# Kernel optimization log

Hardware: AMD Instinct MI355X
Metric: run time of the kernel (lower is better)

Reference implementation:

```python
import jax, jax.numpy as jnp
from jax import lax

D_MODEL = 1024
BATCH = 2
SEQ = 8192
DEPTH = 4
DEC_BATCH = 128
DEC_SEQ = 1
PAST_LEN = 8192

N_MIXERS = 3
N_LAYERS_A = (DEPTH + 2) // 3
N_LAYERS_B = (DEPTH + 1) // 3
N_LAYERS_C = DEPTH // 3
NORM_EPS = 1e-6
LN_EPS = 1e-5

A_EXPAND = 2
D_A = A_EXPAND * D_MODEL
CHUNK = 128
A_GROUPS = 4

HEAD_DIM = 64
N_HEADS = D_MODEL // HEAD_DIM
N_KV_HEADS = N_HEADS // 8
Q_PER_KV = N_HEADS // N_KV_HEADS
WINDOW = 128
ROPE_THETA = 10000.0

D_RNN = D_MODEL
C_BLOCKS = 4
C_BLOCK_W = D_RNN // C_BLOCKS
CONV_W = 4
LRU_C = 8.0


def rms_norm(x, g):
    xf = x.astype(jnp.float32)
    y = xf * lax.rsqrt(jnp.mean(xf * xf, axis=-1, keepdims=True) + NORM_EPS)
    return (y * g.astype(jnp.float32)).astype(x.dtype)


def layer_norm(x, g, b):
    xf = x.astype(jnp.float32)
    mu = jnp.mean(xf, axis=-1, keepdims=True)
    var = jnp.mean(jnp.square(xf - mu), axis=-1, keepdims=True)
    y = (xf - mu) * lax.rsqrt(var + LN_EPS)
    return (y * g.astype(jnp.float32) + b.astype(jnp.float32)).astype(x.dtype)


def rope(x, pos):
    half = HEAD_DIM // 2
    inv_freq = ROPE_THETA ** (-jnp.arange(half, dtype=jnp.float32) / half)
    ang = pos.astype(jnp.float32)[:, None] * inv_freq[None, :]
    cos = jnp.cos(ang)[:, None, :]
    sin = jnp.sin(ang)[:, None, :]
    xf = x.astype(jnp.float32)
    x1, x2 = xf[..., :half], xf[..., half:]
    return jnp.concatenate([x1 * cos - x2 * sin, x2 * cos + x1 * sin], axis=-1).astype(x.dtype)


def sink_softmax(scores, mask, sinks):
    s = jnp.where(mask, scores.astype(jnp.float32), -jnp.inf)
    sink = sinks.astype(jnp.float32)[..., None, None]
    m = jnp.maximum(jnp.max(s, axis=-1, keepdims=True), sink)
    e = jnp.exp(s - m)
    return e / (jnp.sum(e, axis=-1, keepdims=True) + jnp.exp(sink - m))


def mixer_a(h, w_in, ln_g, ln_b, w_s, b_s, w_out):
    bsz, t_len, _ = h.shape
    u, v, g = jnp.split(h @ w_in, 3, axis=-1)
    u = jax.nn.gelu(u)
    v = layer_norm(jax.nn.gelu(v), ln_g, ln_b)
    n_chunks = -(-t_len // CHUNK)
    pad = n_chunks * CHUNK - t_len
    vc = jnp.pad(v, ((0, 0), (0, pad), (0, 0))).reshape(bsz, n_chunks, CHUNK, A_GROUPS, D_A // A_GROUPS)
    causal = jnp.tril(jnp.ones((CHUNK, CHUNK), dtype=bool))
    ws = jnp.where(causal[None], w_s, 0.0)
    mixed = jnp.einsum('gts,bnsgc->bntgc', ws, vc) + b_s.T[None, None, :, :, None]
    mixed = mixed.reshape(bsz, n_chunks * CHUNK, D_A)[:, :t_len]
    out = (u * mixed * jax.nn.silu(g)) @ w_out
    return out, v


def project_b(h, w_in):
    bsz, t_len, _ = h.shape
    qd, kd = N_HEADS * HEAD_DIM, N_KV_HEADS * HEAD_DIM
    z = h @ w_in
    q = z[..., :qd].reshape(bsz, t_len, N_HEADS, HEAD_DIM)
    k = z[..., qd:qd + kd].reshape(bsz, t_len, N_KV_HEADS, HEAD_DIM)
    v = z[..., qd + kd:qd + 2 * kd].reshape(bsz, t_len, N_KV_HEADS, HEAD_DIM)
    g = z[..., qd + 2 * kd:]
    return q, k, v, g


def mixer_b_prompt(h, w_in, sinks, w_out):
    bsz, t_len, _ = h.shape
    q, k, v, g = project_b(h, w_in)
    pos = jnp.arange(t_len, dtype=jnp.int32)
    q, k = rope(q, pos), rope(k, pos)
    nb = t_len // WINDOW
    qb = q.reshape(bsz, nb, WINDOW, N_KV_HEADS, Q_PER_KV, HEAD_DIM)
    kb = k.reshape(bsz, nb, WINDOW, N_KV_HEADS, HEAD_DIM)
    vb = v.reshape(bsz, nb, WINDOW, N_KV_HEADS, HEAD_DIM)
    prev = lambda a: jnp.pad(a, ((0, 0), (1, 0), (0, 0), (0, 0), (0, 0)))[:, :-1]
    kk = jnp.concatenate([prev(kb), kb], axis=2)
    vv = jnp.concatenate([prev(vb), vb], axis=2)
    scores = jnp.einsum('bnqkgd,bnskd->bnkgqs', qb, kk) * (HEAD_DIM ** -0.5)
    blk = jnp.arange(nb)[:, None, None]
    qpos = blk * WINDOW + jnp.arange(WINDOW)[None, :, None]
    kpos = (blk - 1) * WINDOW + jnp.arange(2 * WINDOW)[None, None, :]
    mask = (kpos <= qpos) & (qpos - kpos <= WINDOW) & (kpos >= 0)
    p = sink_softmax(scores, mask[None, :, None, None], sinks.reshape(N_KV_HEADS, Q_PER_KV))
    o = jnp.einsum('bnkgqs,bnskd->bnqkgd', p.astype(vv.dtype), vv).reshape(bsz, t_len, N_HEADS * HEAD_DIM)
    out = (o * jax.nn.silu(g)) @ w_out
    keep = min(WINDOW, t_len)
    return out, k[:, t_len - keep:], v[:, t_len - keep:]


def mixer_b_sample(h, buf_k, buf_v, w_in, sinks, w_out):
    bsz, t_len, _ = h.shape
    wb = buf_k.shape[1]
    q, k, v, g = project_b(h, w_in)
    qpos = PAST_LEN + jnp.arange(t_len, dtype=jnp.int32)
    q, k = rope(q, qpos), rope(k, qpos)
    kk = jnp.concatenate([buf_k.astype(k.dtype), k], axis=1)
    vv = jnp.concatenate([buf_v.astype(v.dtype), v], axis=1)
    kpos = jnp.concatenate([PAST_LEN - wb + jnp.arange(wb, dtype=jnp.int32), qpos])
    qg = q.reshape(bsz, t_len, N_KV_HEADS, Q_PER_KV, HEAD_DIM)
    scores = jnp.einsum('btkgd,bskd->bkgts', qg, kk) * (HEAD_DIM ** -0.5)
    mask = (kpos[None, :] <= qpos[:, None]) & (qpos[:, None] - kpos[None, :] <= WINDOW)
    p = sink_softmax(scores, mask, sinks.reshape(N_KV_HEADS, Q_PER_KV))
    o = jnp.einsum('bkgts,bskd->btkgd', p.astype(vv.dtype), vv).reshape(bsz, t_len, N_HEADS * HEAD_DIM)
    out = (o * jax.nn.silu(g)) @ w_out
    keep = min(WINDOW, wb + t_len)
    return out, kk[:, wb + t_len - keep:], vv[:, wb + t_len - keep:]


def mixer_c(h, conv_buf, h0, pos, w_in, conv_w, conv_b, w_a, b_a, w_x, b_x, lam, w_out):
    bsz, t_len, _ = h.shape
    xr, g = jnp.split(h @ w_in, 2, axis=-1)
    xpad = jnp.concatenate([conv_buf.astype(xr.dtype), xr], axis=1)
    xc = conv_b + xpad[:, 0:t_len] * conv_w[0]
    for tap in range(1, CONV_W):
        xc = xc + xpad[:, tap:tap + t_len] * conv_w[tap]
    new_conv = xpad[:, t_len:]
    xblk = xc.reshape(bsz, t_len, C_BLOCKS, C_BLOCK_W)
    r = jax.nn.sigmoid(jnp.einsum('btnc,ncd->btnd', xblk, w_a).reshape(bsz, t_len, D_RNN) + b_a)
    i_gate = jax.nn.sigmoid(jnp.einsum('btnc,ncd->btnd', xblk, w_x).reshape(bsz, t_len, D_RNN) + b_x)
    log_a = -LRU_C * r.astype(jnp.float32) * jax.nn.softplus(-lam.astype(jnp.float32))
    a = jnp.exp(log_a)
    mult = jnp.sqrt(-jnp.expm1(2.0 * log_a))
    mult = jnp.where((pos == 0)[None, :, None], 1.0, mult)
    bterm = mult * (i_gate * xc).astype(jnp.float32)
    bterm = bterm.at[:, 0].add(a[:, 0] * h0.astype(jnp.float32))

    def combine(left, right):
        a1, b1 = left
        a2, b2 = right
        return a1 * a2, a2 * b1 + b2

    _, hs = lax.associative_scan(combine, (a, bterm), axis=1)
    out = (hs.astype(h.dtype) * jax.nn.silu(g)) @ w_out
    return out, new_conv, hs[:, -1]


def setup_inputs(seed: int = 0) -> dict:
    key = jax.random.key(seed)
    ks = jax.random.split(key, 32)
    f32 = jnp.float32

    def nrm(k, shape, scale):
        return jax.random.normal(k, shape, f32) * scale

    w_buf = min(WINDOW, PAST_LEN)
    qkvg = 2 * N_HEADS * HEAD_DIM + 2 * N_KV_HEADS * HEAD_DIM
    u = jax.random.uniform(ks[29], (N_LAYERS_C, D_RNN), f32, 0.9, 0.999)
    base = u ** (1.0 / LRU_C)
    c_lam = jnp.log(base) - jnp.log1p(-base)
    return {
        'x_prompt': nrm(ks[0], (BATCH, SEQ, D_MODEL), 1.0),
        'x_sample': nrm(ks[1], (DEC_BATCH, DEC_SEQ, D_MODEL), 1.0),
        'cache_b_k': nrm(ks[2], (N_LAYERS_B, DEC_BATCH, w_buf, N_KV_HEADS, HEAD_DIM), 1.0),
        'cache_b_v': nrm(ks[3], (N_LAYERS_B, DEC_BATCH, w_buf, N_KV_HEADS, HEAD_DIM), 1.0),
        'state_c_conv': nrm(ks[4], (N_LAYERS_C, DEC_BATCH, CONV_W - 1, D_RNN), 1.0),
        'state_c_h': nrm(ks[5], (N_LAYERS_C, DEC_BATCH, D_RNN), 0.5),
        'norm_pre': 1.0 + nrm(ks[6], (DEPTH, D_MODEL), 0.02),
        'norm_post': 1.0 + nrm(ks[7], (DEPTH, D_MODEL), 0.02),
        'a_w_in': nrm(ks[8], (N_LAYERS_A, D_MODEL, 3 * D_A), D_MODEL ** -0.5),
        'a_ln_g': 1.0 + nrm(ks[9], (N_LAYERS_A, D_A), 0.02),
        'a_ln_b': nrm(ks[10], (N_LAYERS_A, D_A), 0.02),
        'a_w_s': nrm(ks[11], (N_LAYERS_A, A_GROUPS, CHUNK, CHUNK), CHUNK ** -0.5),
        'a_b_s': 1.0 + nrm(ks[12], (N_LAYERS_A, A_GROUPS, CHUNK), 0.02),
        'a_w_out': nrm(ks[13], (N_LAYERS_A, D_A, D_MODEL), D_A ** -0.5),
        'b_w_in': nrm(ks[14], (N_LAYERS_B, D_MODEL, qkvg), D_MODEL ** -0.5),
        'b_sinks': nrm(ks[15], (N_LAYERS_B, N_HEADS), 1.0),
        'b_w_out': nrm(ks[16], (N_LAYERS_B, N_HEADS * HEAD_DIM, D_MODEL), (N_HEADS * HEAD_DIM) ** -0.5),
        'c_w_in': nrm(ks[17], (N_LAYERS_C, D_MODEL, 2 * D_RNN), D_MODEL ** -0.5),
        'c_conv_w': nrm(ks[18], (N_LAYERS_C, CONV_W, D_RNN), CONV_W ** -0.5),
        'c_conv_b': nrm(ks[19], (N_LAYERS_C, D_RNN), 0.02),
        'c_w_a': nrm(ks[20], (N_LAYERS_C, C_BLOCKS, C_BLOCK_W, C_BLOCK_W), C_BLOCK_W ** -0.5),
        'c_b_a': nrm(ks[21], (N_LAYERS_C, D_RNN), 0.02),
        'c_w_x': nrm(ks[22], (N_LAYERS_C, C_BLOCKS, C_BLOCK_W, C_BLOCK_W), C_BLOCK_W ** -0.5),
        'c_b_x': nrm(ks[23], (N_LAYERS_C, D_RNN), 0.02),
        'c_lam': c_lam,
        'c_w_out': nrm(ks[24], (N_LAYERS_C, D_RNN, D_MODEL), D_RNN ** -0.5),
    }


def reference(x_prompt, x_sample, cache_b_k, cache_b_v, state_c_conv, state_c_h,
              norm_pre, norm_post,
              a_w_in, a_ln_g, a_ln_b, a_w_s, a_b_s, a_w_out,
              b_w_in, b_sinks, b_w_out,
              c_w_in, c_conv_w, c_conv_b, c_w_a, c_b_a, c_w_x, c_b_x, c_lam, c_w_out):
    xp, xs = x_prompt, x_sample
    pos_p = jnp.arange(xp.shape[1], dtype=jnp.int32)
    pos_s = PAST_LEN + jnp.arange(xs.shape[1], dtype=jnp.int32)
    a_v_s = []
    b_kp, b_vp, b_ks, b_vs = [], [], [], []
    c_cp, c_hp, c_cs, c_hs = [], [], [], []
    for i in range(DEPTH):
        kind, j = i % N_MIXERS, i // N_MIXERS
        hp = rms_norm(xp, norm_pre[i])
        hs = rms_norm(xs, norm_pre[i])
        if kind == 0:
            yp, _ = mixer_a(hp, a_w_in[j], a_ln_g[j], a_ln_b[j], a_w_s[j], a_b_s[j], a_w_out[j])
            ys, vs = mixer_a(hs, a_w_in[j], a_ln_g[j], a_ln_b[j], a_w_s[j], a_b_s[j], a_w_out[j])
            a_v_s.append(vs)
        elif kind == 1:
            yp, kp, vp = mixer_b_prompt(hp, b_w_in[j], b_sinks[j], b_w_out[j])
            ys, ks_, vs_ = mixer_b_sample(hs, cache_b_k[j], cache_b_v[j], b_w_in[j], b_sinks[j], b_w_out[j])
            b_kp.append(kp); b_vp.append(vp); b_ks.append(ks_); b_vs.append(vs_)
# ... rest of the reference not shown
```

## Files before the change

### kernel.hip

```cpp
#include <hip/hip_runtime.h>
#include <hip/hip_cooperative_groups.h>
#include <stdint.h>
#include <stdio.h>
#include <math.h>
namespace cg = cooperative_groups;

#ifndef ONE_LAUNCH
#define ONE_LAUNCH 1
#endif

typedef unsigned short bf16_t;
typedef short bf16x8 __attribute__((ext_vector_type(8)));
typedef float f32x4 __attribute__((ext_vector_type(4)));
typedef unsigned u32x4 __attribute__((ext_vector_type(4)));
typedef unsigned u32x2 __attribute__((ext_vector_type(2)));

constexpr int M_P = 16384, M_S = 128, MT = 16512, D = 1024, SEQ = 8192;
constexpr int NTHREADS = 256;
constexpr int SMEM_BYTES = 65536;

constexpr size_t O_X = 0;
constexpr size_t O_AV = (size_t)MT * D;
constexpr size_t O_BKP = O_AV + 2 * 128 * 2048;
constexpr size_t O_BVP = O_BKP + 2 * 128 * 128;
constexpr size_t O_BKS = O_BVP + 2 * 128 * 128;
constexpr size_t O_BVS = O_BKS + 128 * 128 * 128;
constexpr size_t O_CCP = O_BVS + 128 * 128 * 128;
constexpr size_t O_CHP = O_CCP + 2 * 3 * 1024;
constexpr size_t O_CCS = O_CHP + 2 * 1024;
constexpr size_t O_CHS = O_CCS + 128 * 3 * 1024;
constexpr size_t O_END = O_CHS + 128 * 1024;

constexpr size_t W_A_IN = 0;
constexpr size_t W_A_OUT = W_A_IN + (size_t)2 * 6144 * 1024 * 2;
constexpr size_t W_B_IN = W_A_OUT + (size_t)2 * 1024 * 2048 * 2;
constexpr size_t W_B_OUT = W_B_IN + (size_t)2304 * 1024 * 2;
constexpr size_t W_C_IN = W_B_OUT + (size_t)1024 * 1024 * 2;
constexpr size_t W_C_G = W_C_IN + (size_t)2048 * 1024 * 2;
constexpr size_t W_C_OUT = W_C_G + (size_t)4 * 512 * 256 * 2;
constexpr size_t W_WS_A = W_C_OUT + (size_t)1024 * 1024 * 2;
constexpr size_t W_ROPE = W_WS_A + (size_t)2 * 4 * 128 * 128 * 2;
constexpr size_t W_H = W_ROPE + (size_t)8193 * 64 * 4;
constexpr size_t W_BUF1 = W_H + (size_t)MT * 1024 * 2;
constexpr size_t W_BUF2 = W_BUF1 + (size_t)MT * 2048 * 2;
constexpr size_t W_KB = W_BUF2 + (size_t)MT * 2048 * 2;
constexpr size_t W_STATS = W_KB;
constexpr size_t W_CARRY = W_KB + (size_t)MT * 256 * 2;
constexpr size_t W_YPART = W_CARRY + (size_t)128 * 1024 * 2 * 4;
constexpr size_t W_XB = W_YPART + (size_t)8 * 128 * 1024 * 4;
constexpr size_t W_SP = W_XB + (size_t)MT * 1024 * 2;
constexpr size_t W_END = W_SP + 4096;

struct Params {
    const float* in[26];
    float* out;
    unsigned char* ws;
    int ph_lo, ph_hi;
};

__device__ __forceinline__ unsigned cvt_pk(float lo, float hi) {
    unsigned r;
    asm("v_cvt_pk_bf16_f32 %0, %1, %2" : "=v"(r) : "v"(lo), "v"(hi));
    return r;
}
__device__ __forceinline__ float bf_lo(unsigned u) { return __uint_as_float(u << 16); }
__device__ __forceinline__ float bf_hi(unsigned u) { return __uint_as_float(u & 0xffff0000u); }
__device__ __forceinline__ float bf2f(bf16_t h) { return __uint_as_float(((unsigned)h) << 16); }
__device__ __forceinline__ float sigmoid_f(float x) { return __builtin_amdgcn_rcpf(1.f + __expf(-x)); }
__device__ __forceinline__ float silu_f(float x) { return x * sigmoid_f(x); }
__device__ __forceinline__ float gelu_f(float x) { return x * sigmoid_f(1.5957691216057308f * (x + 0.044715f * x * x * x)); }
__device__ __forceinline__ float gelu_silu(float u, float g) {
    const float eu = __expf(-1.5957691216057308f * (u + 0.044715f * u * u * u)), eg = __expf(-g);
    const float den = (1.f + eu) * (1.f + eg);
    return (u * g) * __builtin_amdgcn_rcpf(den);
}
template <int CTRL> __device__ __forceinline__ float dpp_add(float x) {
    return x + __builtin_bit_cast(float, __builtin_amdgcn_update_dpp(0, __builtin_bit_cast(int, x), CTRL, 0xF, 0xF, true));
}
__device__ __forceinline__ float row16_sum(float x) {
    x = dpp_add<0xB1>(x);
    x = dpp_add<0x4E>(x);
    x = dpp_add<0x141>(x);
    x = dpp_add<0x140>(x);
    return x;
// ... 116 lines not shown
    for (int kt = 0; kt < nk; kt += 2) {
        {
            bf16_t* w = smem + ((kt + 2) & 3) * 8192;
            r2s32(w, tid, st.ra0);
            r2s32(w + 4096, tid, st.rb0);
            const int kn = (kt + 4 < nk ? kt + 4 : nk - 1) * 32;
            g2r32(A, lda, m0, kn, tid, st.ra0);
            g2r32(Bt, ldb, n0, kn, tid, st.rb0);
            ldfrag(smem + ((kt + 1) & 3) * 8192, a1, b1, wr, wc, fr, co);
            mma16<TRANS>(a0, b0, acc);
            __syncthreads();
        }
        {
            bf16_t* w = smem + ((kt + 3) & 3) * 8192;
            r2s32(w, tid, st.ra1);
            r2s32(w + 4096, tid, st.rb1);
            const int kn = (kt + 5 < nk ? kt + 5 : nk - 1) * 32;
            g2r32(A, lda, m0, kn, tid, st.ra1);
            g2r32(Bt, ldb, n0, kn, tid, st.rb1);
            ldfrag(smem + ((kt + 2) & 3) * 8192, a0, b0, wr, wc, fr, co);
            mma16<TRANS>(a1, b1, acc);
            __syncthreads();
        }
    }
    if (has_next) {
        g2r32(An, lda, m0n, 0, tid, st.ra0);
        g2r32(Bn, ldb, n0n, 0, tid, st.rb0);
        g2r32(An, lda, m0n, 32, tid, st.ra1);
        g2r32(Bn, ldb, n0n, 32, tid, st.rb1);
    }
    epi(acc, m0, n0, wr, wc, lane);
}

__device__ __forceinline__ void wt_tile(const float* colptr, int ldsrc, bf16_t* dst, int ldd, float* tile, int tid) {
    const int tx = tid & 63, ty = tid >> 6;
    float v[16];
#pragma unroll
    for (int q = 0; q < 16; ++q) v[q] = colptr[(size_t)(ty + 4 * q) * ldsrc];
#pragma unroll
    for (int q = 0; q < 16; ++q) tile[(ty + 4 * q) * 65 + tx] = v[q];
    __syncthreads();
    const int c2 = tid & 31, r0 = tid >> 5;
#pragma unroll
    for (int rr = r0; rr < 64; rr += 8)
        *(unsigned*)(dst + (size_t)rr * ldd + 2 * c2) = cvt_pk(tile[(2 * c2) * 65 + rr], tile[(2 * c2 + 1) * 65 + rr]);
    __syncthreads();
}

__device__ __forceinline__ void sincos_d(double x, double& s, double& c) {
    const double k = rint(x * 0.63661977236758134308);
    double r = fma(-k, 1.57079632673412561417e+00, x);
    r = fma(-k, 6.07710050650619224932e-11, r);
    const double z = r * r;
    const double sp = r + r * z * (-1.66666666666666324348e-01 + z * (8.33333333332248946124e-03 + z * (-1.98412698298579493134e-04 + z * (2.75573137070700676789e-06 + z * (-2.50507602534068634195e-08 + z * 1.58969099521155010221e-10)))));
    const double cp = 1.0 - 0.5 * z + z * z * (4.16666666666666019037e-02 + z * (-1.38888888888741095749e-03 + z * (2.48015872894767294178e-05 + z * (-2.75573143513906633035e-07 + z * (2.08757232129817482790e-09 + z * -1.13596475577881948265e-11)))));
    const int q = ((int)k) & 3;
    s = (q == 0) ? sp : (q == 1) ? cp : (q == 2) ? -sp : -cp;
    c = (q == 0) ? cp : (q == 1) ? -sp : (q == 2) ? -cp : sp;
}

__device__ __forceinline__ void norm_phase(const float* __restrict__ Y, const float* __restrict__ Ypart, int nsplit, const float* xin_p, const float* xin_s,
                                           bf16_t* Xb, bool storeXb, float* Xf, const float* gpost, const float* gpre, bf16_t* H) {
    const int lane = threadIdx.x & 63;
    const int gw = blockIdx.x * 4 + (threadIdx.x >> 6), nw = gridDim.x * 4;
    for (int ri = gw; ri < MT; ri += nw) {
        const int row = ri < M_S ? M_P + ri : ri - M_S;
        f32x4 x[4];
        if (xin_p) {
            const float* xr = row < M_P ? xin_p + (size_t)row * D : xin_s + (size_t)(row - M_P) * D;
#pragma unroll
            for (int j = 0; j < 4; ++j) x[j] = *(const f32x4*)(xr + j * 256 + lane * 4);
// ... 26 lines not shown
                    for (int u = 0; u < 4; ++u)
#pragma unroll
                        for (int j = 0; j < 4; ++j) y[j] += t[u][j];
                }
            }
#pragma unroll
            for (int j = 0; j < 4; ++j) ss += y[j].x * y[j].x + y[j].y * y[j].y + y[j].z * y[j].z + y[j].w * y[j].w;
            ss = wave_sum(ss);
            const float rstd = rsqrtf(ss * (1.f / 1024.f) + 1e-6f);
#pragma unroll
            for (int j = 0; j < 4; ++j) {
                const f32x4 g = *(const f32x4*)(gpost + j * 256 + lane * 4);
                x[j] = x[j] + y[j] * rstd * g;
            }
        }
        if (storeXb) {
#pragma unroll
            for (int j = 0; j < 4; ++j) {
                u32x2 w;
                w.x = cvt_pk(x[j].x, x[j].y);
                w.y = cvt_pk(x[j].z, x[j].w);
                *(u32x2*)(Xb + (size_t)row * D + j * 256 + lane * 4) = w;
            }
        }
        if (Xf) {
#pragma unroll
            for (int j = 0; j < 4; ++j) *(f32x4*)(Xf + (size_t)row * D + j * 256 + lane * 4) = x[j];
        }
        if (gpre) {
            float ss = 0.f;
#pragma unroll
            for (int j = 0; j < 4; ++j) ss += x[j].x * x[j].x + x[j].y * x[j].y + x[j].z * x[j].z + x[j].w * x[j].w;
            ss = wave_sum(ss);
            const float rstd = rsqrtf(ss * (1.f / 1024.f) + 1e-6f);
#pragma unroll
            for (int j = 0; j < 4; ++j) {
                const f32x4 g = *(const f32x4*)(gpre + j * 256 + lane * 4);
                const f32x4 h = x[j] * rstd * g;
                u32x2 w;
                w.x = cvt_pk(h.x, h.y);
                w.y = cvt_pk(h.z, h.w);
                *(u32x2*)(H + (size_t)row * D + j * 256 + lane * 4) = w;
            }
        }
    }
}

constexpr int WT_FIRST = 96 * 16;
constexpr int WT_TOTAL = 2 * 96 * 16 + 2 * 16 * 32 + 36 * 16 + 256 + 32 * 16 + 128 + 256;
__device__ __forceinline__ void wt_jobs(const Params& p, unsigned char* smem, int lo, int hi, int w, int nw) {
    float* tile = (float*)smem;
    const int tid = threadIdx.x, tx = tid & 63;
    constexpr int T_AIN = 96 * 16, T_AOUT = 16 * 32, T_BIN = 36 * 16, T_BOUT = 256, T_CIN = 32 * 16, T_CG = 128, T_COUT = 256;
    for (int it = lo + w; it < hi; it += nw) {
        int r = it;
        if (r < 2 * T_AIN) {
            const int j = r / T_AIN; r -= j * T_AIN;
            const int nt = r >> 4, kt = r & 15, np = permcol(nt * 64 + tx);
            int col;
            const int T = np >> 7, w = np & 127;
            if (T < 32) {
                const int wc = w >> 6, jn = (w >> 4) & 3, i = w & 15;
                col = ((jn < 2) ? 0 : 4096) + 64 * T + 32 * wc + 16 * (jn & 1) + i;
            } else col = 2048 + (np - 4096);
            wt_tile(p.in[8] + (size_t)j * 1024 * 6144 + (size_t)(kt * 64) * 6144 + col, 6144,
                    (bf16_t*)(p.ws + W_A_IN) + (size_t)j * 6144 * 1024 + (size_t)(nt * 64) * 1024 + kt * 64, 1024, tile, tid);
            continue;
        }
        r -= 2 * T_AIN;
        if (r < 2 * T_AOUT) {
            const int j = r / T_AOUT; r -= j * T_AOUT;
            const int nt = r >> 5, kt = r & 31;
            wt_tile(p.in[13] + (size_t)j * 2048 * 1024 + (size_t)(kt * 64) * 1024 + permcol(nt * 64 + tx), 1024,
                    (bf16_t*)(p.ws + W_A_OUT) + (size_t)j * 1024 * 2048 + (size_t)(nt * 64) * 2048 + kt * 64, 2048, tile, tid);
            continue;
        }
        r -= 2 * T_AOUT;
        if (r < T_BIN) {
            const int nt = r >> 4, kt = r & 15;
            wt_tile(p.in[14] + (size_t)(kt * 64) * 2304 + permcol(nt * 64 + tx), 2304, (bf16_t*)(p.ws + W_B_IN) + (size_t)(nt * 64) * 1024 + kt * 64, 1024, tile, tid);
            continue;
        }
        r -= T_BIN;
        if (r < T_BOUT) {
            const int nt = r >> 4, kt = r & 15;
            wt_tile(p.in[16] + (size_t)(kt * 64) * 1024 + permcol(nt * 64 + tx), 1024, (bf16_t*)(p.ws + W_B_OUT) + (size_t)(nt * 64) * 1024 + kt * 64, 1024, tile, tid);
            continue;
        }
        r -= T_BOUT;
        if (r < T_CIN) {
            const int nt = r >> 4, kt = r & 15;
            wt_tile(p.in[17] + (size_t)(kt * 64) * 2048 + permcol(nt * 64 + tx), 2048, (bf16_t*)(p.ws + W_C_IN) + (size_t)(nt * 64) * 1024 + kt * 64, 1024, tile, tid);
            continue;
        }
        r -= T_CIN;
        if (r < T_CG) {
            const int blk = r >> 5, rr = r & 31, nt = rr >> 2, kt = rr & 3;
            const int np = permcol(nt * 64 + tx), j4 = np >> 7, w = np & 127, wc = w >> 6, jn = (w >> 4) & 3, i = w & 15;
            const int dl = 64 * j4 + 32 * wc + 16 * (jn & 1) + i;
            const float* src = ((jn < 2) ? p.in[20] : p.in[22]) + (size_t)blk * 65536;
            wt_tile(src + (size_t)(kt * 64) * 256 + dl, 256, (bf16_t*)(p.ws + W_C_G) + (size_t)blk * 512 * 256 + (size_t)(nt * 64) * 256 + kt * 64, 256, tile, tid);
            continue;
        }
        r -= T_CG;
        {
            const int nt = r >> 4, kt = r & 15;
            wt_tile(p.in[24 + 1] + (size_t)(kt * 64) * 1024 + permcol(nt * 64 + tx), 1024, (bf16_t*)(p.ws + W_C_OUT) + (size_t)(nt * 64) * 1024 + kt * 64, 1024, tile, tid);
        }
    }
}

__device__ __forceinline__ void prep_phase(const Params& p, unsigned char* smem) {
    const int tid = threadIdx.x;
    wt_jobs(p, smem, 0, WT_FIRST, blockIdx.x, gridDim.x);
    const int gt = blockIdx.x * NTHREADS + tid, gn = gridDim.x * NTHREADS;
    {
        bf16_t* wsa = (bf16_t*)(p.ws + W_WS_A);
        const float* src = p.in[11];
        for (int idx = gt; idx < 2 * 4 * 128 * 128 / 2; idx += gn) {
            const int e = idx * 2, t = (e >> 7) & 127, s = e & 127;
            const float a = (s <= t) ? src[e] : 0.f, b = (s + 1 <= t) ? src[e + 1] : 0.f;
            *(unsigned*)(wsa + e) = cvt_pk(a, b);
        }
    }
    if (gt < 1024) ((float*)(p.ws + W_SP))[gt] = log1pf(__expf(-p.in[24][gt]));
    {
        float* rt = (float*)(p.ws + W_ROPE);
        for (int idx = gt; idx < 8193 * 32; idx += gn) {
            const int pos = idx >> 5, i = idx & 31;
            const float ang = (float)pos * exp2f(-(float)i * (13.287712379549449f / 32.0f));
            double s, c;
            sincos_d((double)ang, s, c);
            rt[pos * 64 + i] = (float)c;
            rt[pos * 64 + 32 + i] = (float)s;
        }
    }
    norm_phase(nullptr, nullptr, 0, p.in[0], p.in[1], nullptr, false, nullptr, nullptr, p.in[6], (bf16_t*)(p.ws + W_H));
}

struct EpiUG {
    bf16_t* P;
    int T;
    __device__ __forceinline__ void operator()(f32x4 (&acc)[4][4], int m0, int n0, int wr, int wc, int lane) const {
        const int fr = lane & 15, fq = lane >> 4;
#pragma unroll
        for (int i = 0; i < 4; ++i) {
            const int m = m0 + wr * 64 + i * 16 + fr;
            const int ch = 64 * T + 32 * wc + 8 * fq;
            u32x4 w;
            {
                const f32x4 u = acc[i][0], g = acc[i][2];
                w.x = cvt_pk(gelu_silu(u.x, g.x), gelu_silu(u.y, g.y));
                w.y = cvt_pk(gelu_silu(u.z, g.z), gelu_silu(u.w, g.w));
            }
            {
                const f32x4 u = acc[i][1], g = acc[i][3];
                w.z = cvt_pk(gelu_silu(u.x, g.x), gelu_silu(u.y, g.y));
                w.w = cvt_pk(gelu_silu(u.z, g.z), gelu_silu(u.w, g.w));
            }
            *(u32x4*)(P + (size_t)m * 2048 + ch) = w;
        }
    }
};
struct EpiV {
    bf16_t* GVt;
    float* stats;
    int mt, tv;
    __device__ __forceinline__ void operator()(f32x4 (&acc)[4][4], int m0, int n0, int wr, int wc, int lane) const {
        const int fr = lane & 15, fq = lane >> 4;
#pragma unroll
        for (int i = 0; i < 4; ++i) {
            const int sl = wr * 64 + i * 16 + fq * 4;
            f32x4 sum = {0.f, 0.f, 0.f, 0.f}, sq = {0.f, 0.f, 0.f, 0.f};
#pragma unroll
            for (int jn = 0; jn < 4; ++jn) {
                const int ch = 128 * tv + wc * 64 + 32 * (jn >> 1) + perm32(16 * (jn & 1) + fr);
                f32x4 v = acc[i][jn];
                v.x = gelu_f(v.x); v.y = gelu_f(v.y); v.z = gelu_f(v.z); v.w = gelu_f(v.w);
                u32x2 w;
                w.x = cvt_pk(v.x, v.y);
                w.y = cvt_pk(v.z, v.w);
                *(u32x2*)(GVt + ((size_t)mt * 2048 + ch) * 128 + sl) = w;
                sum += v;
                sq += v * v;
            }
            sum.x = row16_sum(sum.x); sum.y = row16_sum(sum.y); sum.z = row16_sum(sum.z); sum.w = row16_sum(sum.w);
            sq.x = row16_sum(sq.x); sq.y = row16_sum(sq.y); sq.z = row16_sum(sq.z); sq.w = row16_sum(sq.w);
            if (fr == 0) {
                float* st = stats + (size_t)(m0 + sl) * 64 + (tv * 2 + wc) * 2;
                st[0] = sum.x; st[1] = sq.x;
                st[64] = sum.y; st[65] = sq.y;
                st[128] = sum.z; st[129] = sq.z;
                st[192] = sum.w; st[193] = sq.w;
            }
        }
    }
};

__device__ __forceinline__ void a_in_phase(const Params& p, int j, bf16_t* smem) {
    const bf16_t* H = (const bf16_t*)(p.ws + W_H);
    const bf16_t* Wt = (const bf16_t*)(p.ws + W_A_IN) + (size_t)j * 6144 * 1024;
    bf16_t* P = (bf16_t*)(p.ws + W_BUF1);
    bf16_t* GVt = (bf16_t*)(p.ws + W_BUF2);
    float* stats = (float*)(p.ws + W_STATS);
    Stage st;
    bool pre = false;
    for (int t = blockIdx.x; t < 129 * 48; t += gridDim.x) {
        const int mt = t / 48, nt = t % 48;
        const int tn = t + gridDim.x;
        const bool hn = tn < 129 * 48;
        const int m0n = (tn / 48) * 128, n0n = (tn % 48) * 128;
        if (nt < 32) {
            EpiUG e{P, nt};
            gemm_tile<true>(H, 1024, Wt, 1024, 1024, mt * 128, nt * 128, smem, e, st, pre, hn, H, Wt, m0n, n0n);
        } else {
            EpiV e{GVt, stats, mt, nt - 32};
            gemm_tile<false>(H, 1024, Wt, 1024, 1024, mt * 128, nt * 128, smem, e, st, pre, hn, H, Wt, m0n, n0n);
        }
        pre = hn;
    }
    if (j == 0) {
        const int busy = (129 * 48) % gridDim.x, idle = gridDim.x - busy;
        if (idle > 0 && (int)blockIdx.x >= busy) wt_jobs(p, (unsigned char*)smem, WT_FIRST, WT_TOTAL, blockIdx.x - busy, idle);
        else if (idle <= 0) wt_jobs(p, (unsigned char*)smem, WT_FIRST, WT_TOTAL, blockIdx.x, gridDim.x);
    }
}

__device__ __forceinline__ void a_mix_phase(const Params& p, int j, bf16_t* smem) {
    const int tid = threadIdx.x, wid = tid >> 6, lane = tid & 63, wr = wid >> 1, wc = wid & 1, fr = lane & 15, fq = lane >> 4;
    bf16_t* P = (bf16_t*)(p.ws + W_BUF1);
    const bf16_t* GVt = (const bf16_t*)(p.ws + W_BUF2);
    const float* stats = (const float*)(p.ws + W_STATS);
    const bf16_t* wsa = (const bf16_t*)(p.ws + W_WS_A) + (size_t)j * 4 * 128 * 128;
    const float* ln_g = p.in[9] + j * 2048;
    const float* ln_b = p.in[10] + j * 2048;
    const float* b_s = p.in[12] + j * 4 * 128;
    const float* w_s = p.in[11] + (size_t)j * 4 * 128 * 128;
    float* av_out = p.out + O_AV + (size_t)j * 128 * 2048;
    bf16_t* As = smem;
    bf16_t* Bs = smem + 16384;
    float* mu = (float*)(smem + 16384);
    float* rs = mu + 128;
    for (int it = blockIdx.x; it < 129 * 16; it += gridDim.x) {
        const int chunk = it >> 4, g = (it >> 2) & 3, slab = it & 3;
        const bool samp = (chunk == 128);
        f32x4 sv[8];
        {
            const float* stp = stats + (size_t)(chunk * 128 + (tid >> 1)) * 64 + (tid & 1) * 32;
#pragma unroll
// ... 231 lines not shown
    __device__ __forceinline__ void operator()(f32x4 (&acc)[4][4], int m0, int n0, int wr, int wc, int lane) const {
        const int fr = lane & 15, fq = lane >> 4;
#pragma unroll
        for (int i = 0; i < 4; ++i) {
            const int m = m0 + wr * 64 + i * 16 + fq * 4;
#pragma unroll
            for (int jn = 0; jn < 4; ++jn) {
                const int d = jn * 16 + fr;
                const f32x4 a = acc[i][jn];
                if (m < M_P) {
                    const int t = m & (SEQ - 1), b = m >> 13;
                    u32x2 w;
                    w.x = cvt_pk(a.x, a.y);
                    w.y = cvt_pk(a.z, a.w);
                    *(u32x2*)(Vt + ((size_t)(b * 2 + wc) * 64 + d) * SEQ + t) = w;
                    if (t >= SEQ - 128) {
                        float* o = out + O_BVP + ((size_t)(b * 128 + t - (SEQ - 128)) * 2 + wc) * 64 + d;
                        o[0] = a.x; o[128] = a.y; o[256] = a.z; o[384] = a.w;
                    }
                } else {
                    float* o = out + O_BVS + ((size_t)((m - M_P) * 128 + 127) * 2 + wc) * 64 + d;
                    o[0] = a.x; o[16384] = a.y; o[32768] = a.z; o[49152] = a.w;
                }
            }
        }
    }
};

struct EpiB {
    bf16_t *Q, *SG, *KV;
    const float* rope;
    float* out;
    int nt;
    __device__ __forceinline__ void operator()(f32x4 (&acc)[4][4], int m0, int n0, int wr, int wc, int lane) const {
        const int fr = lane & 15, fq = lane >> 4;
        if (nt < 9) {
            const bool isk = (nt == 8);
            const float scale = isk ? 1.0f : 0.125f;
#pragma unroll
            for (int i = 0; i < 4; ++i) {
                const int m = m0 + wr * 64 + i * 16 + fr;
                const int pos = (m < M_P) ? (m & (SEQ - 1)) : SEQ;
                const float* rt = rope + (size_t)pos * 64;
                const int d = 8 * fq;
                f32x4 o1[2], o2[2];
#pragma unroll
                for (int jl = 0; jl < 2; ++jl) {
                    const f32x4 c = *(const f32x4*)(rt + d + 4 * jl), s = *(const f32x4*)(rt + 32 + d + 4 * jl);
                    const f32x4 x1 = acc[i][jl], x2 = acc[i][jl + 2];
                    o1[jl] = (x1 * c - x2 * s) * scale;
                    o2[jl] = (x2 * c + x1 * s) * scale;
                }
                u32x4 w1, w2;
                w1.x = cvt_pk(o1[0].x, o1[0].y); w1.y = cvt_pk(o1[0].z, o1[0].w); w1.z = cvt_pk(o1[1].x, o1[1].y); w1.w = cvt_pk(o1[1].z, o1[1].w);
                w2.x = cvt_pk(o2[0].x, o2[0].y); w2.y = cvt_pk(o2[0].z, o2[0].w); w2.z = cvt_pk(o2[1].x, o2[1].y); w2.w = cvt_pk(o2[1].z, o2[1].w);
                bf16_t* dst = isk ? KV + (size_t)m * 256 + wc * 64 + d : Q + (size_t)m * 1024 + nt * 128 + wc * 64 + d;
                *(u32x4*)dst = w1;
                *(u32x4*)(dst + 32) = w2;
                if (isk) {
                    float* o = nullptr;
                    if (m < M_P) {
                        const int t = m & (SEQ - 1), b = m >> 13;
                        if (t >= SEQ - 128) o = out + O_BKP + ((size_t)(b * 128 + t - (SEQ - 128)) * 2 + wc) * 64 + d;
                    } else o = out + O_BKS + ((size_t)((m - M_P) * 128 + 127) * 2 + wc) * 64 + d;
                    if (o) { *(f32x4*)o = o1[0]; *(f32x4*)(o + 4) = o1[1]; *(f32x4*)(o + 32) = o2[0]; *(f32x4*)(o + 36) = o2[1]; }
                }
            }
        } else if (nt == 9) {
// ... 3 lines not shown
                float* o = nullptr;
                if (m < M_P) {
                    const int t = m & (SEQ - 1), b = m >> 13;
                    if (t >= SEQ - 128) o = out + O_BVP + ((size_t)(b * 128 + t - (SEQ - 128)) * 2 + wc) * 64;
                } else o = out + O_BVS + ((size_t)((m - M_P) * 128 + 127) * 2 + wc) * 64;
#pragma unroll
                for (int g2 = 0; g2 < 2; ++g2) {
                    const int d = 32 * g2 + 8 * fq;
                    const f32x4 a = acc[i][2 * g2], b = acc[i][2 * g2 + 1];
                    u32x4 w;
                    w.x = cvt_pk(a.x, a.y); w.y = cvt_pk(a.z, a.w); w.z = cvt_pk(b.x, b.y); w.w = cvt_pk(b.z, b.w);
                    *(u32x4*)(KV + (size_t)m * 256 + 128 + wc * 64 + d) = w;
                    if (o) { *(f32x4*)(o + d) = a; *(f32x4*)(o + d + 4) = b; }
                }
            }
        } else {
#pragma unroll
            for (int i = 0; i < 4; ++i) {
                const int m = m0 + wr * 64 + i * 16 + fr;
#pragma unroll
                for (int g2 = 0; g2 < 2; ++g2) {
                    const f32x4 a = acc[i][2 * g2], b = acc[i][2 * g2 + 1];
                    u32x4 w;
                    w.x = cvt_pk(silu_f(a.x), silu_f(a.y)); w.y = cvt_pk(silu_f(a.z), silu_f(a.w));
                    w.z = cvt_pk(silu_f(b.x), silu_f(b.y)); w.w = cvt_pk(silu_f(b.z), silu_f(b.w));
                    *(u32x4*)(SG + (size_t)m * 1024 + (nt - 10) * 128 + wc * 64 + 32 * g2 + 8 * fq) = w;
                }
            }
        }
    }
};

__device__ __forceinline__ void b_in_phase(const Params& p, bf16_t* smem) {
    const bf16_t* H = (const bf16_t*)(p.ws + W_H);
    const bf16_t* Wt = (const bf16_t*)(p.ws + W_B_IN);
    bf16_t* Q = (bf16_t*)(p.ws + W_BUF1);
    bf16_t* SG = Q + (size_t)MT * 1024;
    bf16_t* KV = (bf16_t*)(p.ws + W_KB);
    const float* rope = (const float*)(p.ws + W_ROPE);
    Stage st;
    bool pre = false;
    for (int t = blockIdx.x; t < 129 * 18; t += gridDim.x) {
        const int mt = t < 2064 ? (t >> 4) : ((t - 2064) >> 1), nt = t < 2064 ? (t & 15) : 16 + ((t - 2064) & 1);
        const int tn = t + gridDim.x;
        const bool hn = tn < 129 * 18;
        const int mtn = tn < 2064 ? (tn >> 4) : ((tn - 2064) >> 1), ntn = tn < 2064 ? (tn & 15) : 16 + ((tn - 2064) & 1);
        EpiB e{Q, SG, KV, rope, p.out, nt};
        gemm_tile<true>(H, 1024, Wt, 1024, 1024, mt * 128, nt * 128, smem, e, st, pre, hn, H, Wt, mtn * 128, ntn * 128);
        pre = hn;
    }
}

constexpr int VT_LD = 256;
__device__ __forceinline__ void attn_prompt_item(const Params& p, int item, bf16_t* smem) {
    const int tid = threadIdx.x, w = tid >> 6, lane = tid & 63, fr = lane & 15, fq = lane >> 4;
    const int half = item & 1, kvh = (item >> 1) & 1, nb = (item >> 2) & 63, b = item >> 8;
    const bf16_t* Q = (const bf16_t*)(p.ws + W_BUF1);
    const bf16_t* SG = Q + (size_t)MT * 1024;
    const bf16_t* KV = (const bf16_t*)(p.ws + W_KB);
    bf16_t* Z = (bf16_t*)(p.ws + W_H);
    bf16_t* Ks = smem;
    bf16_t* Vs = smem + 16384;
    const int row0 = b * SEQ + nb * 128;
    u32x4 kraw[8], vraw[8];
#pragma unroll
    for (int i = 0; i < 8; ++i) {
        const int c = tid + 256 * i, key = c >> 3, kc = c & 7;
        kraw[i] = (u32x4){0u, 0u, 0u, 0u};
        vraw[i] = (u32x4){0u, 0u, 0u, 0u};
        if (nb > 0 || key >= 128) {
            const bf16_t* src_row = KV + (size_t)(row0 - 128 + key) * 256 + kvh * 64 + kc * 8;
            kraw[i] = *(const u32x4*)src_row;
            vraw[i] = *(const u32x4*)(src_row + 128);
        }
    }
    __syncthreads();
#pragma unroll
    for (int i = 0; i < 8; ++i) {
        const int c = tid + 256 * i, key = c >> 3, kc = c & 7;
        *(u32x4*)(Ks + (kc >> 2) * 8192 + key * 32 + swz(key, kc & 3)) = kraw[i];
// ... 184 lines not shown
        }
#pragma unroll
        for (int i = 0; i < 4; ++i) {
            const int c = tid + 256 * (hb * 4 + i), key = c >> 4, d4 = (c & 15) * 4;
            if (key >= 1) *(f32x4*)(ovs + ((size_t)(b * 128 + key - 1) * 2 + kvh) * 64 + d4) = vreg[i];
            float* kp = kv + key * 65 + d4;
            kp[0] = vreg[i].x; kp[1] = vreg[i].y; kp[2] = vreg[i].z; kp[3] = vreg[i].w;
        }
    }
    if (tid < 16) { float* kp = kv + 128 * 65 + tid * 4; kp[0] = vnew.x; kp[1] = vnew.y; kp[2] = vnew.z; kp[3] = vnew.w; }
    __syncthreads();
    float o0 = 0.f, o1 = 0.f;
#pragma unroll 8
    for (int key = 0; key < 129; ++key) {
        const float pv = ps[g * 132 + key];
        o0 += pv * kv[key * 65 + l];
        o1 += pv * kv[key * 65 + l + 32];
    }
    const size_t ro = (size_t)row * 1024 + h * 64;
    Z[ro + l] = (bf16_t)(cvt_pk(o0 * bf2f(SG[ro + l]), 0.f) & 0xffff);
    Z[ro + l + 32] = (bf16_t)(cvt_pk(o1 * bf2f(SG[ro + l + 32]), 0.f) & 0xffff);
}

__device__ __forceinline__ void b_attn_phase(const Params& p, unsigned char* smem_raw) {
    for (int it = blockIdx.x; it < 768; it += gridDim.x) {
        if (it < 512) attn_prompt_item(p, it, (bf16_t*)smem_raw);
        else attn_sample_item(p, it - 512, smem_raw);
    }
}

struct EpiAct {
    bf16_t* XR;
    int ldo, col0, act;
    __device__ __forceinline__ void operator()(f32x4 (&acc)[4][4], int m0, int n0, int wr, int wc, int lane) const {
        const int fr = lane & 15, fq = lane >> 4;
        bf16_t* O = act ? XR + (size_t)MT * 1024 - 1024 : XR;
#pragma unroll
        for (int i = 0; i < 4; ++i) {
            const int m = m0 + wr * 64 + i * 16 + fr;
#pragma unroll
            for (int g2 = 0; g2 < 2; ++g2) {
                f32x4 a = acc[i][2 * g2], b = acc[i][2 * g2 + 1];
                if (act) {
                    a.x = silu_f(a.x); a.y = silu_f(a.y); a.z = silu_f(a.z); a.w = silu_f(a.w);
                    b.x = silu_f(b.x); b.y = silu_f(b.y); b.z = silu_f(b.z); b.w = silu_f(b.w);
                }
                u32x4 w;
                w.x = cvt_pk(a.x, a.y); w.y = cvt_pk(a.z, a.w); w.z = cvt_pk(b.x, b.y); w.w = cvt_pk(b.z, b.w);
                *(u32x4*)(O + (size_t)m * ldo + col0 + wc * 64 + 32 * g2 + 8 * fq) = w;
            }
        }
    }
};
__device__ __forceinline__ void c_in_phase(const Params& p, bf16_t* smem) {
    const bf16_t* H = (const bf16_t*)(p.ws + W_H);
    const bf16_t* Wt = (const bf16_t*)(p.ws + W_C_IN);
    bf16_t* XR = (bf16_t*)(p.ws + W_BUF1);
    bf16_t* SG = XR + (size_t)MT * 1024;
    Stage st;
    bool pre = false;
    for (int t = blockIdx.x; t < 129 * 16; t += gridDim.x) {
        const int mt = t >> 4, nt = t & 15;
        const int tn = t + gridDim.x;
        const bool hn = tn < 129 * 16;
        EpiAct e{XR, 1024, nt * 128, nt >= 8};
        gemm_tile<true>(H, 1024, Wt, 1024, 1024, mt * 128, nt * 128, smem, e, st, pre, hn, H, Wt, (tn >> 4) * 128, (tn & 15) * 128);
        pre = hn;
    }
}

__device__ __forceinline__ void unpack8(const u32x4 v, float (&x)[8]) {
    x[0] = bf_lo(v.x); x[1] = bf_hi(v.x); x[2] = bf_lo(v.y); x[3] = bf_hi(v.y);
    x[4] = bf_lo(v.z); x[5] = bf_hi(v.z); x[6] = bf_lo(v.w); x[7] = bf_hi(v.w);
}

__device__ __forceinline__ void c_conv_phase(const Params& p) {
    const bf16_t* XR = (const bf16_t*)(p.ws + W_BUF1);
    bf16_t* XC = (bf16_t*)(p.ws + W_H);
    const float* cw = p.in[18];
    const float* cb = p.in[19];
    const float* st = p.in[4];
    const int gt = blockIdx.x * NTHREADS + threadIdx.x, gn = gridDim.x * NTHREADS;
    const int c0 = (gt & 127) * 8;
    float w0[8], w1[8], w2[8], w3[8], bias[8];
#pragma unroll
    for (int e = 0; e < 8; ++e) {
        w0[e] = cw[c0 + e]; w1[e] = cw[1024 + c0 + e]; w2[e] = cw[2048 + c0 + e]; w3[e] = cw[3072 + c0 + e]; bias[e] = cb[c0 + e];
    }
    for (int run = gt >> 7; run < M_P / 8; run += gn >> 7) {
        const int r0 = run * 8, t0 = r0 & (SEQ - 1), b = r0 >> 13;
        u32x4 raw[11];
#pragma unroll
        for (int q = 0; q < 11; ++q) {
            raw[q] = (u32x4){0u, 0u, 0u, 0u};
            if (q >= 3 || t0 > 0) raw[q] = *(const u32x4*)(XR + (size_t)(r0 - 3 + q) * 1024 + c0);
        }
        float x0[8], x1[8], x2[8], x3[8];
        unpack8(raw[0], x0); unpack8(raw[1], x1); unpack8(raw[2], x2);
// ... 162 lines not shown
for (int r0 = 0; r0 < 128; r0 += 32) {
                float av[32];
                bf16_t bv[32], sv[32];
#pragma unroll
                for (int q = 0; q < 32; ++q) {
                    const size_t o = base + (size_t)(r0 + q) * 1024;
                    av[q] = 1.0f - bf2f(((const bf16_t*)Aa)[o]); bv[q] = Bb[o]; sv[q] = SG[o];
                }
#pragma unroll
                for (int q = 0; q < 32; ++q) {
                    h = av[q] * h + bf2f(bv[q]);
                    Z[base + (size_t)(r0 + q) * 1024] = (bf16_t)(cvt_pk(h * bf2f(sv[q]), 0.f) & 0xffff);
                }
            }
            if (ci == 63) p.out[O_CHP + (size_t)b * 1024 + d] = h;
        } else {
            const int s = it - 512, d = (s & 3) * 256 + threadIdx.x, b = s >> 2;
            const size_t o = (size_t)(M_P + b) * 1024 + d;
            const float h = (1.0f - bf2f(((const bf16_t*)Aa)[o])) * p.in[5][(size_t)b * 1024 + d] + bf2f(Bb[o]);
            Z[o] = (bf16_t)(cvt_pk(h * bf2f(SG[o]), 0.f) & 0xffff);
            p.out[O_CHS + (size_t)b * 1024 + d] = h;
        }
    }
}

constexpr int N_PHASES = 20;

__device__ __forceinline__ void run_phase(const Params& p, int ph, unsigned char* smem_raw) {
    bf16_t* smem = (bf16_t*)smem_raw;
    float* Y = (float*)(p.ws + W_BUF2);
    float* YP = (float*)(p.ws + W_YPART);
    float* X = p.out + O_X;
    bf16_t* XB = (bf16_t*)(p.ws + W_XB);
    bf16_t* H = (bf16_t*)(p.ws + W_H);
    switch (ph) {
        case 0: prep_phase(p, smem_raw); break;
        case 1: a_in_phase(p, 0, smem); break;
        case 2: a_mix_phase(p, 0, smem); break;
        case 3: out_gemm_phase((const bf16_t*)(p.ws + W_BUF1), 2048, (const bf16_t*)(p.ws + W_A_OUT), Y, YP, smem); break;
        case 4: norm_phase(Y, YP, 8, p.in[0], p.in[1], XB, true, nullptr, p.in[7] + 0 * 1024, p.in[6] + 1 * 1024, H); break;
        case 5: b_in_phase(p, smem); break;
        case 6: b_attn_phase(p, smem_raw); break;
        case 7: out_gemm_phase(H, 1024, (const bf16_t*)(p.ws + W_B_OUT), Y, YP, smem); break;
        case 8: norm_phase(Y, YP, 4, nullptr, nullptr, XB, true, nullptr, p.in[7] + 1 * 1024, p.in[6] + 2 * 1024, H); break;
        case 9: c_in_phase(p, smem); break;
        case 10: c_conv_phase(p); break;
        case 11: c_gate_phase(p, smem); break;
        case 12: c_scan1_phase(p); break;
        case 13: c_scan2_phase(p); break;
        case 14: out_gemm_phase(H, 1024, (const bf16_t*)(p.ws + W_C_OUT), Y, YP, smem); break;
        case 15: norm_phase(Y, YP, 4, nullptr, nullptr, XB, true, nullptr, p.in[7] + 2 * 1024, p.in[6] + 3 * 1024, H); break;
        case 16: a_in_phase(p, 1, smem); break;
        case 17: a_mix_phase(p, 1, smem); break;
        case 18: out_gemm_phase((const bf16_t*)(p.ws + W_BUF1), 2048, (const bf16_t*)(p.ws + W_A_OUT) + (size_t)1024 * 2048, Y, YP, smem); break;
        case 19: norm_phase(Y, YP, 8, nullptr, nullptr, XB, false, X, p.in[7] + 3 * 1024, nullptr, H); break;
        default: break;
    }
}


#define XB_TMO      128
#define XB_XCNT(j)  (256  + 64 * (j))
#define XB_XSUB(j)  (1280 + 64 * (j))
#define XB_XGEN(j)  (2304 + 64 * (j))
#define XB_TOP      3328
#define XB_TOPGEN   3392
#define XCD_BAR_WORDS 3456
#define XB_SPIN_CAP (1u << 20)
__device__ __forceinline__ unsigned xb_ld(unsigned* p) { return __hip_atomic_load(p, __ATOMIC_RELAXED, __HIP_MEMORY_SCOPE_AGENT); }
__device__ __forceinline__ unsigned xb_add(unsigned* p, unsigned v) { return __hip_atomic_fetch_add(p, v, __ATOMIC_RELAXED, __HIP_MEMORY_SCOPE_AGENT); }
__device__ __forceinline__ unsigned xb_xcc_id() { return (unsigned)__builtin_amdgcn_s_getreg((3 << 11) | 20) & 0xFu; }
#define XB_SPIN(cond, bar) do { unsigned _sp = 0; while (cond) { __builtin_amdgcn_s_sleep(1); \
    if ((++_sp & 255u) == 0u) { if (xb_ld(&(bar)[XB_TMO])) break; if (_sp > XB_SPIN_CAP) { atomicAdd(&(bar)[XB_TMO], 1u); break; } } } } while (0)
struct XcdBarrier { unsigned* bar; unsigned x, nloc, nx; };
__device__ __forceinline__ void xcd_barrier_complete(unsigned* bar, unsigned x, unsigned& nloc, unsigned& nx) {
    const unsigned G = gridDim.x;
    unsigned sum, cnt, mine, sp = 0u;
    for (;;) {
        sum = 0u; cnt = 0u; mine = 0u;
#pragma unroll
        for (unsigned j = 0; j < 16; ++j) { const unsigned c = xb_ld(&bar[XB_XCNT(j)]); sum += c; cnt += (c > 0u) ? 1u : 0u; mine = (j == x) ? c : mine; }
        if (sum == G) break;
        __builtin_amdgcn_s_sleep(1);
        if ((++sp & 255u) == 0u) { if (xb_ld(&bar[XB_TMO])) break; if (sp > XB_SPIN_CAP) { atomicAdd(&bar[XB_TMO], 1u); break; } }
// ... 100 lines not shown
```

Measured before the change: 1.686 ms.

## Fold pre-RMSNorm gain into input weights and apply row rstd in GEMM epilogues

The pre-norm gain vectors are multiplied into the input-projection weights during the one-time weight transform. The norm pass then stores only a per-row reciprocal RMS instead of writing a separate normalized bf16 activation buffer. The input GEMMs read the bf16 residual copy directly and scale each accumulator row by the stored rstd in their epilogues. This removes one full activation write and read per layer, at the cost of slightly different bf16 rounding and a few extra multiplies in each epilogue.

```diff
diff --git a/kernel.hip b/kernel.hip
--- a/kernel.hip
+++ b/kernel.hip
@@ -49,7 +49,8 @@
 constexpr size_t W_YPART = W_CARRY + (size_t)128 * 1024 * 2 * 4;
 constexpr size_t W_XB = W_YPART + (size_t)8 * 128 * 1024 * 4;
 constexpr size_t W_SP = W_XB + (size_t)MT * 1024 * 2;
-constexpr size_t W_END = W_SP + 4096;
+constexpr size_t W_RS = W_SP + 4096;
+constexpr size_t W_END = W_RS + (size_t)MT * 4;
 
 struct Params {
     const float* in[26];
@@ -232,11 +233,15 @@
     epi(acc, m0, n0, wr, wc, lane);
 }
 
-__device__ __forceinline__ void wt_tile(const float* colptr, int ldsrc, bf16_t* dst, int ldd, float* tile, int tid) {
+__device__ __forceinline__ void wt_tile(const float* colptr, int ldsrc, bf16_t* dst, int ldd, float* tile, int tid, const float* ksc = nullptr) {
     const int tx = tid & 63, ty = tid >> 6;
     float v[16];
 #pragma unroll
     for (int q = 0; q < 16; ++q) v[q] = colptr[(size_t)(ty + 4 * q) * ldsrc];
+    if (ksc) {
+#pragma unroll
+        for (int q = 0; q < 16; ++q) v[q] *= ksc[ty + 4 * q];
+    }
 #pragma unroll
     for (int q = 0; q < 16; ++q) tile[(ty + 4 * q) * 65 + tx] = v[q];
     __syncthreads();
@@ -329,16 +334,7 @@
 #pragma unroll
             for (int j = 0; j < 4; ++j) ss += x[j].x * x[j].x + x[j].y * x[j].y + x[j].z * x[j].z + x[j].w * x[j].w;
             ss = wave_sum(ss);
-            const float rstd = rsqrtf(ss * (1.f / 1024.f) + 1e-6f);
-#pragma unroll
-            for (int j = 0; j < 4; ++j) {
-                const f32x4 g = *(const f32x4*)(gpre + j * 256 + lane * 4);
-                const f32x4 h = x[j] * rstd * g;
-                u32x2 w;
-                w.x = cvt_pk(h.x, h.y);
-                w.y = cvt_pk(h.z, h.w);
-                *(u32x2*)(H + (size_t)row * D + j * 256 + lane * 4) = w;
-            }
+            if (lane == 0) ((float*)H)[row] = rsqrtf(ss * (1.f / 1024.f) + 1e-6f);
         }
     }
 }
@@ -361,7 +357,7 @@
                 col = ((jn < 2) ? 0 : 4096) + 64 * T + 32 * wc + 16 * (jn & 1) + i;
             } else col = 2048 + (np - 4096);
             wt_tile(p.in[8] + (size_t)j * 1024 * 6144 + (size_t)(kt * 64) * 6144 + col, 6144,
-                    (bf16_t*)(p.ws + W_A_IN) + (size_t)j * 6144 * 1024 + (size_t)(nt * 64) * 1024 + kt * 64, 1024, tile, tid);
+                    (bf16_t*)(p.ws + W_A_IN) + (size_t)j * 6144 * 1024 + (size_t)(nt * 64) * 1024 + kt * 64, 1024, tile, tid, p.in[6] + (j == 0 ? 0 : 3) * 1024 + kt * 64);
             continue;
         }
         r -= 2 * T_AIN;
@@ -375,7 +371,7 @@
         r -= 2 * T_AOUT;
         if (r < T_BIN) {
             const int nt = r >> 4, kt = r & 15;
-            wt_tile(p.in[14] + (size_t)(kt * 64) * 2304 + permcol(nt * 64 + tx), 2304, (bf16_t*)(p.ws + W_B_IN) + (size_t)(nt * 64) * 1024 + kt * 64, 1024, tile, tid);
+            wt_tile(p.in[14] + (size_t)(kt * 64) * 2304 + permcol(nt * 64 + tx), 2304, (bf16_t*)(p.ws + W_B_IN) + (size_t)(nt * 64) * 1024 + kt * 64, 1024, tile, tid, p.in[6] + 1 * 1024 + kt * 64);
             continue;
         }
         r -= T_BIN;
@@ -387,7 +383,7 @@
         r -= T_BOUT;
         if (r < T_CIN) {
             const int nt = r >> 4, kt = r & 15;
-            wt_tile(p.in[17] + (size_t)(kt * 64) * 2048 + permcol(nt * 64 + tx), 2048, (bf16_t*)(p.ws + W_C_IN) + (size_t)(nt * 64) * 1024 + kt * 64, 1024, tile, tid);
+            wt_tile(p.in[17] + (size_t)(kt * 64) * 2048 + permcol(nt * 64 + tx), 2048, (bf16_t*)(p.ws + W_C_IN) + (size_t)(nt * 64) * 1024 + kt * 64, 1024, tile, tid, p.in[6] + 2 * 1024 + kt * 64);
             continue;
         }
         r -= T_CIN;
@@ -432,26 +428,28 @@
             rt[pos * 64 + 32 + i] = (float)s;
         }
     }
-    norm_phase(nullptr, nullptr, 0, p.in[0], p.in[1], nullptr, false, nullptr, nullptr, p.in[6], (bf16_t*)(p.ws + W_H));
+    norm_phase(nullptr, nullptr, 0, p.in[0], p.in[1], (bf16_t*)(p.ws + W_XB), true, nullptr, nullptr, p.in[6], (bf16_t*)(p.ws + W_RS));
 }
 
 struct EpiUG {
     bf16_t* P;
     int T;
+    const float* rs;
     __device__ __forceinline__ void operator()(f32x4 (&acc)[4][4], int m0, int n0, int wr, int wc, int lane) const {
         const int fr = lane & 15, fq = lane >> 4;
 #pragma unroll
         for (int i = 0; i < 4; ++i) {
             const int m = m0 + wr * 64 + i * 16 + fr;
             const int ch = 64 * T + 32 * wc + 8 * fq;
+            const float sc = rs[m];
             u32x4 w;
             {
-                const f32x4 u = acc[i][0], g = acc[i][2];
+                const f32x4 u = acc[i][0] * sc, g = acc[i][2] * sc;
                 w.x = cvt_pk(gelu_silu(u.x, g.x), gelu_silu(u.y, g.y));
                 w.y = cvt_pk(gelu_silu(u.z, g.z), gelu_silu(u.w, g.w));
             }
             {
-                const f32x4 u = acc[i][1], g = acc[i][3];
+                const f32x4 u = acc[i][1] * sc, g = acc[i][3] * sc;
                 w.z = cvt_pk(gelu_silu(u.x, g.x), gelu_silu(u.y, g.y));
                 w.w = cvt_pk(gelu_silu(u.z, g.z), gelu_silu(u.w, g.w));
             }
@@ -463,6 +461,7 @@
     bf16_t* GVt;
     float* stats;
     int mt, tv;
+    const float* rs;
     __device__ __forceinline__ void operator()(f32x4 (&acc)[4][4], int m0, int n0, int wr, int wc, int lane) const {
         const int fr = lane & 15, fq = lane >> 4;
 #pragma unroll
@@ -472,7 +471,7 @@
 #pragma unroll
             for (int jn = 0; jn < 4; ++jn) {
                 const int ch = 128 * tv + wc * 64 + 32 * (jn >> 1) + perm32(16 * (jn & 1) + fr);
-                f32x4 v = acc[i][jn];
+                f32x4 v = acc[i][jn] * *(const f32x4*)(rs + m0 + sl);
                 v.x = gelu_f(v.x); v.y = gelu_f(v.y); v.z = gelu_f(v.z); v.w = gelu_f(v.w);
                 u32x2 w;
                 w.x = cvt_pk(v.x, v.y);
@@ -495,7 +494,8 @@
 };
 
 __device__ __forceinline__ void a_in_phase(const Params& p, int j, bf16_t* smem) {
-    const bf16_t* H = (const bf16_t*)(p.ws + W_H);
+    const bf16_t* H = (const bf16_t*)(p.ws + W_XB);
+    const float* RS = (const float*)(p.ws + W_RS);
     const bf16_t* Wt = (const bf16_t*)(p.ws + W_A_IN) + (size_t)j * 6144 * 1024;
     bf16_t* P = (bf16_t*)(p.ws + W_BUF1);
     bf16_t* GVt = (bf16_t*)(p.ws + W_BUF2);
@@ -508,10 +508,10 @@
         const bool hn = tn < 129 * 48;
         const int m0n = (tn / 48) * 128, n0n = (tn % 48) * 128;
         if (nt < 32) {
-            EpiUG e{P, nt};
+            EpiUG e{P, nt, RS};
             gemm_tile<true>(H, 1024, Wt, 1024, 1024, mt * 128, nt * 128, smem, e, st, pre, hn, H, Wt, m0n, n0n);
         } else {
-            EpiV e{GVt, stats, mt, nt - 32};
+            EpiV e{GVt, stats, mt, nt - 32, RS};
             gemm_tile<false>(H, 1024, Wt, 1024, 1024, mt * 128, nt * 128, smem, e, st, pre, hn, H, Wt, m0n, n0n);
         }
         pre = hn;
@@ -809,8 +809,15 @@
     const float* rope;
     float* out;
     int nt;
+    const float* rs;
     __device__ __forceinline__ void operator()(f32x4 (&acc)[4][4], int m0, int n0, int wr, int wc, int lane) const {
         const int fr = lane & 15, fq = lane >> 4;
+#pragma unroll
+        for (int i = 0; i < 4; ++i) {
+            const float sc = rs[m0 + wr * 64 + i * 16 + fr];
+#pragma unroll
+            for (int jn = 0; jn < 4; ++jn) acc[i][jn] = acc[i][jn] * sc;
+        }
         if (nt < 9) {
             const bool isk = (nt == 8);
             const float scale = isk ? 1.0f : 0.125f;
@@ -880,7 +887,8 @@
 };
 
 __device__ __forceinline__ void b_in_phase(const Params& p, bf16_t* smem) {
-    const bf16_t* H = (const bf16_t*)(p.ws + W_H);
+    const bf16_t* H = (const bf16_t*)(p.ws + W_XB);
+    const float* RS = (const float*)(p.ws + W_RS);
     const bf16_t* Wt = (const bf16_t*)(p.ws + W_B_IN);
     bf16_t* Q = (bf16_t*)(p.ws + W_BUF1);
     bf16_t* SG = Q + (size_t)MT * 1024;
@@ -893,7 +901,7 @@
         const int tn = t + gridDim.x;
         const bool hn = tn < 129 * 18;
         const int mtn = tn < 2064 ? (tn >> 4) : ((tn - 2064) >> 1), ntn = tn < 2064 ? (tn & 15) : 16 + ((tn - 2064) & 1);
-        EpiB e{Q, SG, KV, rope, p.out, nt};
+        EpiB e{Q, SG, KV, rope, p.out, nt, RS};
         gemm_tile<true>(H, 1024, Wt, 1024, 1024, mt * 128, nt * 128, smem, e, st, pre, hn, H, Wt, mtn * 128, ntn * 128);
         pre = hn;
     }
@@ -1144,15 +1152,17 @@
 struct EpiAct {
     bf16_t* XR;
     int ldo, col0, act;
+    const float* rs;
     __device__ __forceinline__ void operator()(f32x4 (&acc)[4][4], int m0, int n0, int wr, int wc, int lane) const {
         const int fr = lane & 15, fq = lane >> 4;
         bf16_t* O = act ? XR + (size_t)MT * 1024 - 1024 : XR;
 #pragma unroll
         for (int i = 0; i < 4; ++i) {
             const int m = m0 + wr * 64 + i * 16 + fr;
+            const float sc = rs[m];
 #pragma unroll
             for (int g2 = 0; g2 < 2; ++g2) {
-                f32x4 a = acc[i][2 * g2], b = acc[i][2 * g2 + 1];
+                f32x4 a = acc[i][2 * g2] * sc, b = acc[i][2 * g2 + 1] * sc;
                 if (act) {
                     a.x = silu_f(a.x); a.y = silu_f(a.y); a.z = silu_f(a.z); a.w = silu_f(a.w);
                     b.x = silu_f(b.x); b.y = silu_f(b.y); b.z = silu_f(b.z); b.w = silu_f(b.w);
@@ -1165,7 +1175,8 @@
     }
 };
 __device__ __forceinline__ void c_in_phase(const Params& p, bf16_t* smem) {
-    const bf16_t* H = (const bf16_t*)(p.ws + W_H);
+    const bf16_t* H = (const bf16_t*)(p.ws + W_XB);
+    const float* RS = (const float*)(p.ws + W_RS);
     const bf16_t* Wt = (const bf16_t*)(p.ws + W_C_IN);
     bf16_t* XR = (bf16_t*)(p.ws + W_BUF1);
     bf16_t* SG = XR + (size_t)MT * 1024;
@@ -1175,7 +1186,7 @@
         const int mt = t >> 4, nt = t & 15;
         const int tn = t + gridDim.x;
         const bool hn = tn < 129 * 16;
-        EpiAct e{XR, 1024, nt * 128, nt >= 8};
+        EpiAct e{XR, 1024, nt * 128, nt >= 8, RS};
         gemm_tile<true>(H, 1024, Wt, 1024, 1024, mt * 128, nt * 128, smem, e, st, pre, hn, H, Wt, (tn >> 4) * 128, (tn & 15) * 128);
         pre = hn;
     }
@@ -1404,24 +1415,25 @@
     float* YP = (float*)(p.ws + W_YPART);
     float* X = p.out + O_X;
     bf16_t* XB = (bf16_t*)(p.ws + W_XB);
+    bf16_t* RSB = (bf16_t*)(p.ws + W_RS);
     bf16_t* H = (bf16_t*)(p.ws + W_H);
     switch (ph) {
         case 0: prep_phase(p, smem_raw); break;
         case 1: a_in_phase(p, 0, smem); break;
         case 2: a_mix_phase(p, 0, smem); break;
         case 3: out_gemm_phase((const bf16_t*)(p.ws + W_BUF1), 2048, (const bf16_t*)(p.ws + W_A_OUT), Y, YP, smem); break;
-        case 4: norm_phase(Y, YP, 8, p.in[0], p.in[1], XB, true, nullptr, p.in[7] + 0 * 1024, p.in[6] + 1 * 1024, H); break;
+        case 4: norm_phase(Y, YP, 8, p.in[0], p.in[1], XB, true, nullptr, p.in[7] + 0 * 1024, p.in[6] + 1 * 1024, RSB); break;
         case 5: b_in_phase(p, smem); break;
         case 6: b_attn_phase(p, smem_raw); break;
         case 7: out_gemm_phase(H, 1024, (const bf16_t*)(p.ws + W_B_OUT), Y, YP, smem); break;
-        case 8: norm_phase(Y, YP, 4, nullptr, nullptr, XB, true, nullptr, p.in[7] + 1 * 1024, p.in[6] + 2 * 1024, H); break;
+        case 8: norm_phase(Y, YP, 4, nullptr, nullptr, XB, true, nullptr, p.in[7] + 1 * 1024, p.in[6] + 2 * 1024, RSB); break;
         case 9: c_in_phase(p, smem); break;
         case 10: c_conv_phase(p); break;
         case 11: c_gate_phase(p, smem); break;
         case 12: c_scan1_phase(p); break;
         case 13: c_scan2_phase(p); break;
         case 14: out_gemm_phase(H, 1024, (const bf16_t*)(p.ws + W_C_OUT), Y, YP, smem); break;
-        case 15: norm_phase(Y, YP, 4, nullptr, nullptr, XB, true, nullptr, p.in[7] + 2 * 1024, p.in[6] + 3 * 1024, H); break;
+        case 15: norm_phase(Y, YP, 4, nullptr, nullptr, XB, true, nullptr, p.in[7] + 2 * 1024, p.in[6] + 3 * 1024, RSB); break;
         case 16: a_in_phase(p, 1, smem); break;
         case 17: a_mix_phase(p, 1, smem); break;
         case 18: out_gemm_phase((const bf16_t*)(p.ws + W_BUF1), 2048, (const bf16_t*)(p.ws + W_A_OUT) + (size_t)1024 * 2048, Y, YP, smem); break;
```

Result: no change. 1.676 ms (-0.6%).
